# Kernel optimization log

Hardware: AMD Instinct MI355X
Metric: run time of the kernel (lower is better)

The kernel has to match this reference:

```python
import math
import jax
import jax.numpy as jnp
from jax import lax

D_MODEL = 1024
BATCH = 16
SEQ = 2048
DEPTH = 4

F32 = jnp.float32
MEM_LEN = 256
HEAD_DIM = 64
BLOCK = 128
SWA_HEADS = 8
SWA_KV_HEADS = 2
WINDOW = 128
S5_WIDTH = 512
S5_GROUP = 16
S5_GROUPS = S5_WIDTH // S5_GROUP
S5_STATE = 64
CONV_WIDTH = 512
CONV_K = 31
DIFF_HEADS = 4
DIFF_V_DIM = 2 * HEAD_DIM
CROSS_HEADS = 4
CROSS_HEAD_DIM = 128
CROSS_WIDTH = CROSS_HEADS * CROSS_HEAD_DIM
FFN_DIM = 2816
N_BRANCHES = 4

A_Q = SWA_HEADS * HEAD_DIM
A_KV = SWA_KV_HEADS * HEAD_DIM
D_QK = DIFF_HEADS * 2 * HEAD_DIM
D_V = DIFF_HEADS * DIFF_V_DIM
CONV_IN = 2 * CONV_WIDTH
GATE_COLS = N_BRANCHES * D_MODEL
MIX_IN = A_Q + 2 * A_KV + 2 * D_QK + D_V + S5_WIDTH + CONV_IN + GATE_COLS
MIX_SPLITS = (A_Q, A_Q + A_KV, A_Q + 2 * A_KV, A_Q + 2 * A_KV + D_QK, A_Q + 2 * A_KV + 2 * D_QK, A_Q + 2 * A_KV + 2 * D_QK + D_V, A_Q + 2 * A_KV + 2 * D_QK + D_V + S5_WIDTH, A_Q + 2 * A_KV + 2 * D_QK + D_V + S5_WIDTH + CONV_IN)

DEEPNORM_ALPHA = (2.0 * DEPTH) ** 0.25
DEEPNORM_BETA = (8.0 * DEPTH) ** -0.25
LN_EPS = 1e-5
NEG_INF = -1e30


def layer_norm(x, g, b):
    xf = x.astype(F32)
    mu = jnp.mean(xf, axis=-1, keepdims=True)
    var = jnp.mean(jnp.square(xf - mu), axis=-1, keepdims=True)
    return ((xf - mu) * lax.rsqrt(var + LN_EPS) * g.astype(F32) + b.astype(F32)).astype(x.dtype)


def alibi_slopes(n):
    return jnp.asarray([2.0 ** (-8.0 * (h + 1) / n) for h in range(n)], F32)


def swiglu_ffn(x, w_in, w_out):
    gate, up = jnp.split(x @ w_in, 2, axis=-1)
    return (jax.nn.silu(gate) * up) @ w_out


def swa_sink_attention(q, k, v, sinks):
    B, L = q.shape[0], q.shape[1]
    nb = L // BLOCK
    rep = SWA_HEADS // SWA_KV_HEADS
    qb = q.reshape(B, nb, BLOCK, SWA_KV_HEADS, rep, HEAD_DIM)

    def band(t):
        tb = t.reshape(B, nb, BLOCK, SWA_KV_HEADS, HEAD_DIM)
        tp = jnp.concatenate([jnp.zeros_like(tb[:, :1]), tb], axis=1)
        return jnp.concatenate([tp[:, :-1], tp[:, 1:]], axis=2)

    kb, vb = band(k), band(v)
    s = jnp.einsum('bnqgrd,bnkgd->bngrqk', qb.astype(F32), kb.astype(F32)) / math.sqrt(HEAD_DIM)
    blk = jnp.arange(nb)[:, None, None] * BLOCK
    qpos = blk + jnp.arange(BLOCK)[None, :, None]
    kpos = blk - BLOCK + jnp.arange(2 * BLOCK)[None, None, :]
    dist = qpos - kpos
    valid = (dist >= 0) & (dist < WINDOW) & (kpos >= 0)
    slopes = alibi_slopes(SWA_HEADS).reshape(SWA_KV_HEADS, rep)[None, None, :, :, None, None]
    s = s - slopes * dist.astype(F32)[None, :, None, None]
    s = jnp.where(valid[None, :, None, None], s, NEG_INF)
    sink = sinks.astype(F32).reshape(SWA_KV_HEADS, rep)[None, None, :, :, None, None]
    m = jnp.maximum(jnp.max(s, axis=-1, keepdims=True), sink)
    p = jnp.exp(s - m)
    p = p / (jnp.sum(p, axis=-1, keepdims=True) + jnp.exp(sink - m))
    o = jnp.einsum('bngrqk,bnkgd->bnqgrd', p.astype(v.dtype), vb)
    return o.reshape(B, L, A_Q)


def s5_ssm(u, a_re, a_im, log_step, b_re, b_im, c_re, c_im, d_skip, glu_w, glu_b):
    B, L = u.shape[0], u.shape[1]
    uf = u.astype(F32).reshape(B, L, S5_GROUPS, S5_GROUP)
    step = jnp.exp(log_step.astype(F32))[:, None]
    ar, ai = a_re.astype(F32), a_im.astype(F32)
    mag = jnp.exp(ar * step)
    abar_r, abar_i = mag * jnp.cos(ai * step), mag * jnp.sin(ai * step)
    den = ar * ar + ai * ai
    nr, ni = abar_r - 1.0, abar_i
    coef_r = (nr * ar + ni * ai) / den
    coef_i = (ni * ar - nr * ai) / den
    br, bi = b_re.astype(F32), b_im.astype(F32)
    bbar_r = coef_r[..., None] * br - coef_i[..., None] * bi
    bbar_i = coef_r[..., None] * bi + coef_i[..., None] * br
    bu_r = jnp.einsum('blgc,gpc->blgp', uf, bbar_r)
    bu_i = jnp.einsum('blgc,gpc->blgp', uf, bbar_i)
    a_r = jnp.broadcast_to(abar_r[None, None], (1, L, S5_GROUPS, S5_STATE))
    a_i = jnp.broadcast_to(abar_i[None, None], (1, L, S5_GROUPS, S5_STATE))

    def combine(e1, e2):
        a1r, a1i, b1r, b1i = e1
        a2r, a2i, b2r, b2i = e2
        return (a1r * a2r - a1i * a2i, a1r * a2i + a1i * a2r,
                a2r * b1r - a2i * b1i + b2r, a2r * b1i + a2i * b1r + b2i)

    _, _, xr, xi = lax.associative_scan(combine, (a_r, a_i, bu_r, bu_i), axis=1)
    y = jnp.einsum('gcp,blgp->blgc', c_re.astype(F32), xr) - jnp.einsum('gcp,blgp->blgc', c_im.astype(F32), xi)
    y = y.reshape(B, L, S5_WIDTH) + d_skip.astype(F32) * uf.reshape(B, L, S5_WIDTH)
    y = jax.nn.gelu(y).astype(u.dtype)
    return y * jax.nn.sigmoid(y @ glu_w + glu_b)


def conformer_conv(h, conv_w, conv_b, ln_g, ln_b):
    val, gate = jnp.split(h, 2, axis=-1)
    g = val * jax.nn.sigmoid(gate)
    y = lax.conv_general_dilated(g, conv_w[:, None, :], window_strides=(1,), padding=[(CONV_K - 1, 0)],
                                 dimension_numbers=('NWC', 'WIO', 'NWC'), feature_group_count=CONV_WIDTH)
    y = layer_norm(y + conv_b, ln_g, ln_b)
    return jax.nn.silu(y)


def diff_attention(q, k, v, lam, norm_g, lambda_init):
    B, L = q.shape[0], q.shape[1]
    nb = L // BLOCK
    kf = k.astype(F32).reshape(B, L, DIFF_HEADS, 2, HEAD_DIM)
    vh = v.reshape(B, L, DIFF_HEADS, DIFF_V_DIM)
    qblocks = jnp.moveaxis(q.reshape(B, nb, BLOCK, DIFF_HEADS, 2, HEAD_DIM), 1, 0)
    slopes = alibi_slopes(DIFF_HEADS)[None, :, None, None, None]
    kpos = jnp.arange(L)

    def one_block(args):
        qb, n = args
        s = jnp.einsum('bqhcd,bkhcd->bhcqk', qb.astype(F32), kf) / math.sqrt(HEAD_DIM)
        qpos = n * BLOCK + jnp.arange(BLOCK)
        dist = qpos[:, None] - kpos[None, :]
        s = jnp.where(dist >= 0, s - slopes * dist.astype(F32), NEG_INF)
        p = jax.nn.softmax(s, axis=-1)
        w = p[:, :, 0] - lam * p[:, :, 1]
        return jnp.einsum('bhqk,bkhe->bqhe', w.astype(v.dtype), vh)

    o = lax.map(one_block, (qblocks, jnp.arange(nb)))
    o = jnp.moveaxis(o, 0, 1).reshape(B, L, DIFF_HEADS, DIFF_V_DIM).astype(F32)
    o = o * lax.rsqrt(jnp.mean(o * o, axis=-1, keepdims=True) + LN_EPS) * norm_g.astype(F32) * (1.0 - lambda_init)
    return o.astype(v.dtype).reshape(B, L, D_V)


def hybrid_mixer(x, w_in, swa_sinks, swa_proj, s5_a_re, s5_a_im, s5_log_step, s5_b_re, s5_b_im, s5_c_re, s5_c_im,
                 s5_d, s5_glu_w, s5_glu_b, s5_proj, conv_w, conv_b, conv_ln_g, conv_ln_b, conv_proj,
                 diff_lq1, diff_lk1, diff_lq2, diff_lk2, diff_norm_g, diff_proj, w_out, lambda_init):
    B, L = x.shape[0], x.shape[1]
    h = x @ w_in
    aq, ak, av, dq, dk, dv, su, cu, gl = jnp.split(h, MIX_SPLITS, axis=-1)
    gates = jax.nn.sigmoid(gl).reshape(B, L, N_BRANCHES, D_MODEL)
    y_a = swa_sink_attention(aq, ak, av, swa_sinks) @ swa_proj
    y_b = s5_ssm(su, s5_a_re, s5_a_im, s5_log_step, s5_b_re, s5_b_im, s5_c_re, s5_c_im, s5_d, s5_glu_w, s5_glu_b) @ s5_proj
    y_c = conformer_conv(cu, conv_w, conv_b, conv_ln_g, conv_ln_b) @ conv_proj
    lam = (jnp.exp(jnp.sum(diff_lq1.astype(F32) * diff_lk1.astype(F32)))
           - jnp.exp(jnp.sum(diff_lq2.astype(F32) * diff_lk2.astype(F32))) + lambda_init)
    y_d = diff_attention(dq, dk, dv, lam, diff_norm_g, lambda_init) @ diff_proj
    merged = gates[:, :, 0] * y_a + gates[:, :, 1] * y_b + gates[:, :, 2] * y_c + gates[:, :, 3] * y_d
    return merged @ w_out


def cross_attention(x, mem_n, wq, wkv, wo):
    B, L = x.shape[0], x.shape[1]
    M = mem_n.shape[1]
    q = (x @ wq).reshape(B, L, CROSS_HEADS, CROSS_HEAD_DIM)
    k, v = jnp.split(mem_n @ wkv, 2, axis=-1)
    k = k.reshape(B, M, CROSS_HEADS, CROSS_HEAD_DIM)
    v = v.reshape(B, M, CROSS_HEADS, CROSS_HEAD_DIM)
    s = jnp.einsum('bqhe,bmhe->bhqm', q.astype(F32), k.astype(F32)) / math.sqrt(CROSS_HEAD_DIM)
    p = jax.nn.softmax(s, axis=-1)
    o = jnp.einsum('bhqm,bmhe->bqhe', p.astype(v.dtype), v).reshape(B, L, CROSS_WIDTH)
    return o @ wo


def setup_inputs(seed: int = 0) -> dict:
    key = jax.random.key(seed)
    keys = jax.random.split(key, 64)
    counter = [0]

    def nk():
        counter[0] += 1
        return keys[counter[0] - 1]

    def nrm(shape, scale):
        return scale * jax.random.normal(nk(), shape, F32)

    def gain(shape):
        return 1.0 + nrm(shape, 0.02)

    Ld, D, F = DEPTH, D_MODEL, FFN_DIM
    G, P, C = S5_GROUPS, S5_STATE, S5_GROUP
    inputs = {}
    inputs['x'] = nrm((BATCH, SEQ, D), 1.0)
    inputs['mem'] = nrm((BATCH, MEM_LEN, D), 1.0)
    inputs['ffn1_w_in'] = nrm((Ld, D, 2 * F), D ** -0.5)
    inputs['ffn1_w_out'] = nrm((Ld, F, D), DEEPNORM_BETA * F ** -0.5)
    inputs['ffn1_ln_g'] = gain((Ld, D))
    inputs['ffn1_ln_b'] = nrm((Ld, D), 0.02)
    inputs['mix_w_in'] = nrm((Ld, D, MIX_IN), D ** -0.5)
    inputs['swa_sinks'] = nrm((Ld, SWA_HEADS), 1.0)
    inputs['swa_proj'] = nrm((Ld, A_Q, D), A_Q ** -0.5)
    inputs['s5_a_re'] = -0.5 + nrm((Ld, G, P), 0.01)
    inputs['s5_a_im'] = math.pi * jnp.arange(P, dtype=F32) + nrm((Ld, G, P), 0.01)
    inputs['s5_log_step'] = jax.random.uniform(nk(), (Ld, G), F32, math.log(1e-3), math.log(1e-1))
    inputs['s5_b_re'] = nrm((Ld, G, P, C), (2.0 * C) ** -0.5)
    inputs['s5_b_im'] = nrm((Ld, G, P, C), (2.0 * C) ** -0.5)
    inputs['s5_c_re'] = nrm((Ld, G, C, P), (2.0 * P) ** -0.5)
    inputs['s5_c_im'] = nrm((Ld, G, C, P), (2.0 * P) ** -0.5)
    inputs['s5_d'] = nrm((Ld, S5_WIDTH), 1.0)
    inputs['s5_glu_w'] = nrm((Ld, S5_WIDTH, S5_WIDTH), S5_WIDTH ** -0.5)
    inputs['s5_glu_b'] = nrm((Ld, S5_WIDTH), 0.02)
    inputs['s5_proj'] = nrm((Ld, S5_WIDTH, D), S5_WIDTH ** -0.5)
    inputs['conv_w'] = nrm((Ld, CONV_K, CONV_WIDTH), CONV_K ** -0.5)
# ... rest of the reference not shown
```

## Files before the change

kernel.hip:

```cpp
#include <hip/hip_runtime.h>
#include <hip/hip_cooperative_groups.h>
#include <cstdio>
#include <cstring>
namespace cg = cooperative_groups;

typedef _Float16 hf;
typedef _Float16 h8 __attribute__((ext_vector_type(8)));
typedef _Float16 h4 __attribute__((ext_vector_type(4)));
typedef short s4v __attribute__((ext_vector_type(4)));
typedef float f4 __attribute__((ext_vector_type(4)));

constexpr int NTOK = 32768, SEQ = 2048, FFN = 2816;
constexpr int LDS_BYTES = 140 * 1024;
constexpr int CTL_OFF = 136 * 1024;
constexpr float LOG2E = 1.4426950408889634f;
constexpr float DN_ALPHA = 1.681792830507429f;

struct Params {
  const float* in[45];
  float* out;
  hf *x16, *w1in, *w1out, *wmix, *pswa, *ps5, *pconv, *pdiff, *glu, *wout, *wq, *wo, *wkv, *kvc, *memn;
  hf *aq, *akv, *dq, *dk, *dv, *su, *cu, *s5tmp, *convout, *swo, *dfo;
  unsigned* counters;
  unsigned pad_;
  unsigned pad2_;
};

extern __shared__ __attribute__((aligned(16))) unsigned char smem[];
__device__ __forceinline__ int tidx() { int t = __builtin_amdgcn_workitem_id_x(); asm volatile("" : "+v"(t)); return t; }
typedef const __attribute__((address_space(4))) Params* KP;
__device__ __forceinline__ KP getp() {
  volatile __attribute__((address_space(3))) unsigned* s = (volatile __attribute__((address_space(3))) unsigned*)(smem + 136 * 1024 + 16);
  const unsigned lo = __builtin_amdgcn_readfirstlane(s[0]), hi = __builtin_amdgcn_readfirstlane(s[1]);
  unsigned long long v = ((unsigned long long)hi << 32) | lo;
  asm volatile("" : "+s"(v));
  return (KP)v;
}

#define XB_TMO      128
#define XB_XCNT(j)  (256  + 64 * (j))
#define XB_XSUB(j)  (1280 + 64 * (j))
#define XB_XGEN(j)  (2304 + 64 * (j))
#define XB_TOP      3328
#define XB_TOPGEN   3392
#define XB_SPIN_CAP (1u << 20)
__device__ __forceinline__ unsigned xb_ld(unsigned* p)              { return __hip_atomic_load(p, __ATOMIC_RELAXED, __HIP_MEMORY_SCOPE_AGENT); }
__device__ __forceinline__ unsigned xb_add(unsigned* p, unsigned v) { return __hip_atomic_fetch_add(p, v, __ATOMIC_RELAXED, __HIP_MEMORY_SCOPE_AGENT); }
__device__ __forceinline__ unsigned xb_xcc_id() { return (unsigned)__builtin_amdgcn_s_getreg((3 << 11) | 20) & 0xFu; }
#define XB_SPIN(cond, bar) do { unsigned _sp = 0; while (cond) { __builtin_amdgcn_s_sleep(1); \
    if ((++_sp & 255u) == 0u) { if (xb_ld(&(bar)[XB_TMO])) break; if (_sp > XB_SPIN_CAP) { atomicAdd(&(bar)[XB_TMO], 1u); break; } } } } while (0)
__device__ __forceinline__ void xcd_barrier_complete(unsigned* bar, unsigned x, unsigned& nloc, unsigned& nx) {
  const unsigned G = gridDim.x;
  unsigned sum, cnt, mine, sp = 0u;
  for (;;) {
    sum = 0u; cnt = 0u; mine = 0u;
#pragma unroll
    for (unsigned j = 0; j < 16; ++j) { const unsigned c = xb_ld(&bar[XB_XCNT(j)]); sum += c; cnt += (c > 0u) ? 1u : 0u; mine = (j == x) ? c : mine; }
    if (sum == G) break;
    __builtin_amdgcn_s_sleep(1);
    if ((++sp & 255u) == 0u) { if (xb_ld(&bar[XB_TMO])) break; if (sp > XB_SPIN_CAP) { atomicAdd(&bar[XB_TMO], 1u); break; } }
  }
  nloc = mine > 0u ? mine : 1u; nx = cnt > 0u ? cnt : 1u;
}
__device__ __forceinline__ void gbar() {
  asm volatile("s_waitcnt vmcnt(0)" ::: "memory");
  __syncthreads();
  if (tidx() == 0) {
    unsigned* bar = getp()->counters;
    volatile __attribute__((address_space(3))) unsigned* st = (volatile __attribute__((address_space(3))) unsigned*)(smem + 136 * 1024 + 32);
    const unsigned x = xb_xcc_id();
    __builtin_amdgcn_s_waitcnt(0);
    unsigned nloc = st[0], nx = st[1];
    if (nloc == 0u) { xcd_barrier_complete(bar, x, nloc, nx); st[0] = nloc; st[1] = nx; }
    const unsigned old = xb_add(&bar[XB_XSUB(x)], 1u);
    const unsigned gen = old / nloc;
// ... 53 lines not shown
#define GSA(b, h) (((b)*2 + (h)) * HTB)
#define GSB(b, h) ((4 + (b)*2 + (h)) * HTB)
#define STAGE(bufoff, gbase, ld) do { _Pragma("unroll") for (int _i = 0; _i < 2; ++_i) \
    __builtin_amdgcn_global_load_lds((const unsigned*)((const char*)(gbase) + (unsigned)((sR[_i] * (ld) + sC[_i]) * 2)), (LAS unsigned*)(lds + (bufoff) + ldsw + _i * 8192), 16, 0, 0); } while (0)
#define LDA(dst, b, h) do { _Pragma("unroll") for (int m = 0; m < 4; ++m) _Pragma("unroll") for (int k = 0; k < 2; ++k) dst[m][k] = *(const LAS h8*)(lds + GSA(b, h) + aoff + m * 2048 + k * 1024); } while (0)
#define LDB(dst, b, h) do { _Pragma("unroll") for (int n = 0; n < 2; ++n) _Pragma("unroll") for (int k = 0; k < 2; ++k) dst[n][k] = *(const LAS h8*)(lds + GSB(b, h) + boff + n * 2048 + k * 1024); } while (0)
#define MMA(ai, bj, At_, Bt_) do { __builtin_amdgcn_s_setprio(1); _Pragma("unroll") for (int m = 0; m < 4; ++m) _Pragma("unroll") for (int n = 0; n < 2; ++n) _Pragma("unroll") for (int k = 0; k < 2; ++k) \
      acc[ai][bj][m][n] = __builtin_amdgcn_mfma_f32_16x16x32_f16(Bt_[n][k], At_[m][k], acc[ai][bj][m][n], 0, 0, 0); \
    __builtin_amdgcn_s_setprio(0); } while (0)
#define WAIT_V(n) asm volatile("s_waitcnt vmcnt(" #n ")" ::: "memory")
#define WAIT_L(n) asm volatile("s_waitcnt lgkmcnt(" #n ")" ::: "memory")
#define BAR __builtin_amdgcn_s_barrier()
#define SCHED __builtin_amdgcn_sched_barrier(0)
#define ZERO_ACC _Pragma("unroll") for (int a = 0; a < 2; ++a) _Pragma("unroll") for (int b = 0; b < 2; ++b) _Pragma("unroll") for (int m = 0; m < 4; ++m) _Pragma("unroll") for (int n = 0; n < 2; ++n) acc[a][b][m][n] = (f4){0.f, 0.f, 0.f, 0.f}
  f4 acc[2][2][4][2];
  ZERO_ACC;
  h8 At[4][2], B0[2][2], B1[2][2];
  { const size_t hA = (size_t)HALFT * cur.lda * 2, hB = (size_t)HALFT * cur.ldb * 2;
    STAGE(GSB(0, 0), cur.B, cur.ldb); STAGE(GSB(0, 1), cur.B + hB, cur.ldb); STAGE(GSA(0, 0), cur.A, cur.lda); STAGE(GSA(0, 1), cur.A + hA, cur.lda);
    if (wr == 1) BAR;
    WAIT_V(2); BAR;
    STAGE(GSB(1, 0), cur.B + kstep, cur.ldb); STAGE(GSA(1, 0), cur.A + kstep, cur.lda); STAGE(GSB(1, 1), cur.B + hB + kstep, cur.ldb);
    WAIT_V(6); BAR; }
#pragma unroll 1
  for (;;) {
    const bool has_next = prov(ui + 1, nxt);
    if (!has_next) nxt = cur;
    const int nt = cur.nt;
    const size_t hA = (size_t)HALFT * cur.lda * 2;
#pragma unroll 1
    for (int t = 0; t < nt; t += 2) {
      const bool last = (t + 2 >= nt);
      const char* a1 = cur.A + (size_t)(t + 1) * kstep + hA;
      const char* a2 = last ? nxt.A : cur.A + (size_t)(t + 2) * kstep;
      const char* b2 = last ? nxt.B : cur.B + (size_t)(t + 2) * kstep;
      const int lda2 = last ? nxt.lda : cur.lda, ldb2 = last ? nxt.ldb : cur.ldb;
      const size_t hA2 = (size_t)HALFT * lda2 * 2, hB2 = (size_t)HALFT * ldb2 * 2;
      LDB(B0, 0, 0); LDB(B1, 0, 1); SCHED; LDA(At, 0, 0); STAGE(GSA(1, 1), a1, cur.lda);
      WAIT_V(8); WAIT_L(0); BAR; MMA(0, 0, At, B0); MMA(0, 1, At, B1); BAR; SCHED;
      LDA(At, 0, 1); STAGE(GSB(0, 0), b2, ldb2); STAGE(GSB(0, 1), b2 + hB2, ldb2); STAGE(GSA(0, 0), a2, lda2);
      WAIT_V(8); WAIT_L(0); BAR; MMA(1, 0, At, B0); MMA(1, 1, At, B1); BAR; SCHED;
      LDB(B0, 1, 0); LDB(B1, 1, 1); SCHED; LDA(At, 1, 0); STAGE(GSA(0, 1), a2 + hA2, lda2);
      WAIT_V(8); WAIT_L(0); BAR; MMA(0, 0, At, B0); MMA(0, 1, At, B1); BAR; SCHED;
      LDA(At, 1, 1); STAGE(GSB(1, 0), b2 + kstep, ldb2); STAGE(GSB(1, 1), b2 + hB2 + kstep, ldb2); STAGE(GSA(1, 0), a2 + kstep, lda2);
      WAIT_V(8); WAIT_L(0); BAR; MMA(1, 0, At, B0); MMA(1, 1, At, B1); BAR; SCHED;
    }
    if (wr == 0) BAR;
    epi(acc, cur, wr, wc, fr, fq);
    ZERO_ACC;
    if (!has_next) break;
    cur = nxt; ++ui;
    if (wr == 1) BAR;
  }
  __syncthreads();
#undef GSA
#undef GSB
#undef STAGE
#undef LDA
#undef LDB
#undef MMA
#undef ZERO_ACC
}

#define EPI_ARGS const f4 (&acc)[2][2][4][2], const GU& d, int wr, int wc, int fr, int fq
#define EPI_ROWS _Pragma("unroll") for (int ai = 0; ai < 2; ++ai) _Pragma("unroll") for (int m = 0; m < 4; ++m)
#define EPI_COLS _Pragma("unroll") for (int bj = 0; bj < 2; ++bj) _Pragma("unroll") for (int n = 0; n < 2; ++n)
#define AINL __attribute__((always_inline))

__device__ __forceinline__ float sigmoidf_(float x) { return __builtin_amdgcn_rcpf(1.0f + __builtin_amdgcn_exp2f(-1.4426950408889634f * x)); }
__device__ __forceinline__ h4 cvt4(f4 v) { h4 r; r[0] = (hf)v[0]; r[1] = (hf)v[1]; r[2] = (hf)v[2]; r[3] = (hf)v[3]; return r; }
__device__ __forceinline__ h8 cvt8(f4 a, f4 b) { h8 r; r[0] = (hf)a[0]; r[1] = (hf)a[1]; r[2] = (hf)a[2]; r[3] = (hf)a[3]; r[4] = (hf)b[0]; r[5] = (hf)b[1]; r[6] = (hf)b[2]; r[7] = (hf)b[3]; return r; }
#define EPI_BJ _Pragma("unroll") for (int bj = 0; bj < 2; ++bj)
__device__ __forceinline__ void set_gu(GU& d, const hf* A, int lda, const hf* B, int ldb, int K, int brow, int bcol, int aux) {
  d.A = (const char*)(A + (size_t)brow * lda); d.B = (const char*)(B + (size_t)bcol * ldb); d.lda = lda; d.ldb = ldb; d.nt = K / BK; d.brow = brow; d.bcol = bcol; d.aux = aux;
}

__device__ __forceinline__ void phase_ffn_a(KP p, const hf* w_in, bool with_kv) {
  hf* hidden = p->aq; hf* kvc = p->kvc;
  const hf* x16 = p->x16; const hf* memn = p->memn; const hf* wkv = p->wkv;
  const int nA = 128 * 22, total = nA + (with_kv ? 256 : 0);
  gemm_stream([&](int i, GU& d) AINL -> bool {
      const int L = i * (int)gridDim.x + (int)blockIdx.x; if (L >= total) return false;
      if (L < nA) {
        int wgid = (int)L; const int q = nA / 8, off = wgid / 8, xcd = wgid % 8; wgid = xcd * q + off;
        const int nig = 8 * 22, gid = wgid / nig, fm = gid * 8, pm = fm + ((wgid % nig) % 8), pn = (wgid % nig) / 8;
        set_gu(d, x16, 1024, w_in, 1024, 1024, pm * 256, pn * 256, 0);
      } else {
        const int t = (int)L - nA, l = t >> 6, pm = (t & 63) >> 2, pn = t & 3;
        set_gu(d, memn, 1024, wkv + (size_t)l * 1024 * 1024, 1024, 1024, pm * 256, pn * 256, 1 + l);
      }
      return true; },
    [&](EPI_ARGS) AINL {
      if (d.aux == 0) {
        EPI_ROWS { const long row = d.brow + ai * 128 + wr * 64 + m * 16 + fr;
          f4 v[2];
          _Pragma("unroll") for (int n = 0; n < 2; ++n) { const f4 g = acc[ai][0][m][n], u = acc[ai][1][m][n];
            _Pragma("unroll") for (int j = 0; j < 4; ++j) v[n][j] = g[j] * sigmoidf_(g[j]) * u[j]; }
          *(h8*)(hidden + row * FFN + (d.bcol >> 1) + wc * 32 + fq * 8) = cvt8(v[0], v[1]); }
      } else {
        hf* dst = kvc + (size_t)(d.aux - 1) * 4096 * 1024;
        EPI_ROWS { const long row = d.brow + ai * 128 + wr * 64 + m * 16 + fr;
          EPI_BJ { *(h8*)(dst + row * 1024 + d.bcol + bj * 128 + wc * 32 + fq * 8) = cvt8(acc[ai][bj][m][0], acc[ai][bj][m][1]); } }
      } });
}

__device__ __forceinline__ void phase_resid(KP p, const hf* A, int lda, const hf* Wt, int K, float scale) {
  hf* y16 = p->s5tmp; const hf* res = p->x16;
  gemm_stream([&](int i, GU& d) AINL -> bool { int pm, pn; if (!tile_order(i, 128, 4, pm, pn)) return false; set_gu(d, A, lda, Wt, K, K, pm * 256, pn * 256, 0); return true; },
    [&](EPI_ARGS) AINL {
      EPI_ROWS { const long row = d.brow + ai * 128 + wr * 64 + m * 16 + fr;
        EPI_BJ { const long o = row * 1024 + d.bcol + bj * 128 + wc * 32 + fq * 8;
          const h8 r = *(const h8*)(res + o); f4 v0 = acc[ai][bj][m][0], v1 = acc[ai][bj][m][1];
          _Pragma("unroll") for (int j = 0; j < 4; ++j) { v0[j] = DN_ALPHA * (float)r[j] + scale * v0[j]; v1[j] = DN_ALPHA * (float)r[4 + j] + scale * v1[j]; }
          *(h8*)(y16 + o) = cvt8(v0, v1); } } });
}

__device__ __forceinline__ void phase_mix_a(KP p) {
  gemm_stream([&](int i, GU& d) AINL -> bool { int pm, pn; if (!tile_order(i, 128, 15, pm, pn)) return false; KP q = getp(); set_gu(d, q->x16, 1024, q->wmix, 1024, 1024, pm * 256, pn * 256, pn); return true; },
    [&](EPI_ARGS) AINL {
      const int pn = d.aux; hf* dst; int ldc, coff; KP q = getp();
      if (pn < 2) { dst = q->aq; ldc = 512; coff = pn * 256; }
      else if (pn == 2) { dst = q->akv; ldc = 256; coff = 0; }
      else if (pn < 5) { dst = q->dq; ldc = 512; coff = (pn - 3) * 256; }
      else if (pn < 7) { dst = q->dk; ldc = 512; coff = (pn - 5) * 256; }
      else if (pn < 9) { dst = q->dv; ldc = 512; coff = (pn - 7) * 256; }
      else if (pn < 11) { dst = q->su; ldc = 512; coff = (pn - 9) * 256; }
      else { dst = q->cu; ldc = 1024; coff = (pn - 11) * 256; }
      EPI_ROWS { const long row = d.brow + ai * 128 + wr * 64 + m * 16 + fr;
        EPI_BJ { *(h8*)(dst + row * ldc + coff + bj * 128 + wc * 32 + fq * 8) = cvt8(acc[ai][bj][m][0], acc[ai][bj][m][1]); } } });
}

__device__ __forceinline__ void phase_plain(const hf* A, int lda, const hf* Wt, int K, hf* dst, int ldc, int nM, int nN) {
  gemm_stream([&](int i, GU& d) AINL -> bool { int pm, pn; if (!tile_order(i, nM, nN, pm, pn)) return false; set_gu(d, A, lda, Wt, K, K, pm * 256, pn * 256, 0); return true; },
    [&](EPI_ARGS) AINL {
      EPI_ROWS { const long row = d.brow + ai * 128 + wr * 64 + m * 16 + fr;
        EPI_BJ { *(h8*)(dst + row * ldc + d.bcol + bj * 128 + wc * 32 + fq * 8) = cvt8(acc[ai][bj][m][0], acc[ai][bj][m][1]); } } });
}

__device__ __forceinline__ void phase_s5_glu(KP p, int l) {
  const float* gb = p->in[18] + l * 512; const hf* y = p->s5tmp; hf* dst = p->su; const hf* glu = p->glu;
  gemm_stream([&](int i, GU& d) AINL -> bool { int pm, pn; if (!tile_order(i, 128, 2, pm, pn)) return false; set_gu(d, y, 512, glu, 512, 512, pm * 256, pn * 256, 0); return true; },
    [&](EPI_ARGS) AINL {
      EPI_ROWS { const long row = d.brow + ai * 128 + wr * 64 + m * 16 + fr;
        EPI_BJ { const int col = d.bcol + bj * 128 + wc * 32 + fq * 8;
          const h8 yy = *(const h8*)(y + row * 512 + col); const f4 b0 = *(const f4*)(gb + col), b1 = *(const f4*)(gb + col + 4); f4 v0 = acc[ai][bj][m][0], v1 = acc[ai][bj][m][1];
          _Pragma("unroll") for (int j = 0; j < 4; ++j) { v0[j] = (float)yy[j] * sigmoidf_(v0[j] + b0[j]); v1[j] = (float)yy[4 + j] * sigmoidf_(v1[j] + b1[j]); }
          *(h8*)(dst + row * 512 + col) = cvt8(v0, v1); } } });
}

__device__ __forceinline__ void phase_merge(KP p) {
  gemm_stream([&](int idx, GU& d) AINL -> bool {
      const int it = idx >> 3, s = idx & 7, i = s >> 1; int pm, pn; if (!tile_order(it, 128, 4, pm, pn)) return false;
      KP q = getp();
      if ((s & 1) == 0) set_gu(d, q->x16, 1024, q->wmix + (size_t)(3840 + i * 1024) * 1024, 1024, 1024, pm * 256, pn * 256, s);
      else { const hf* A = i == 0 ? q->swo : i == 1 ? q->su : i == 2 ? q->convout : q->dfo; const hf* W = i == 0 ? q->pswa : i == 1 ? q->ps5 : i == 2 ? q->pconv : q->pdiff;
        set_gu(d, A, 512, W, 512, 512, pm * 256, pn * 256, s); }
      return true; },
    [&](EPI_ARGS) AINL {
      const int s = d.aux; KP q = getp(); hf* gbuf = q->dk; hf* merged = q->cu;
      if ((s & 1) == 0) {
        EPI_ROWS { const long row = d.brow + ai * 128 + wr * 64 + m * 16 + fr;
          EPI_BJ { f4 v0 = acc[ai][bj][m][0], v1 = acc[ai][bj][m][1]; _Pragma("unroll") for (int j = 0; j < 4; ++j) { v0[j] = sigmoidf_(v0[j]); v1[j] = sigmoidf_(v1[j]); }
            *(h8*)(gbuf + row * 1024 + d.bcol + bj * 128 + wc * 32 + fq * 8) = cvt8(v0, v1); } }
      } else {
        EPI_ROWS { const long row = d.brow + ai * 128 + wr * 64 + m * 16 + fr;
          EPI_BJ { const long o = row * 1024 + d.bcol + bj * 128 + wc * 32 + fq * 8;
            const h8 g = *(const h8*)(gbuf + o); f4 v0 = acc[ai][bj][m][0], v1 = acc[ai][bj][m][1];
            _Pragma("unroll") for (int j = 0; j < 4; ++j) { v0[j] *= (float)g[j]; v1[j] *= (float)g[4 + j]; }
            if (s > 1) { const h8 mo = *(const h8*)(merged + o); _Pragma("unroll") for (int j = 0; j < 4; ++j) { v0[j] += (float)mo[j]; v1[j] += (float)mo[4 + j]; } }
// ... 33 lines not shown
      s += (v[i][0] + v[i][1]) + (v[i][2] + v[i][3]); }
    const float mu = wave_sum(s) * (1.0f / 1024.0f);
    float q = 0.f;
    for (int i = 0; i < 4; ++i) for (int j = 0; j < 4; ++j) { const float d = v[i][j] - mu; q += d * d; }
    const float rs = rsqrtf(wave_sum(q) * (1.0f / 1024.0f) + 1e-5f);
    for (int i = 0; i < 4; ++i) { f4 o; for (int j = 0; j < 4; ++j) o[j] = (v[i][j] - mu) * rs * gg[i][j] + bb[i][j];
      if (dst32) *(f4*)(dst32 + (long)r * 1024 + i * 256 + lane * 4) = o;
      *(h4*)(dst16 + (long)r * 1024 + i * 256 + lane * 4) = cvt4(o); }
  }
}

__device__ __forceinline__ void conv_w_job(const float* __restrict__ src, int ld, int K, hf* __restrict__ dst, int NBk  , int mode, int coloff) {
  float* tile = (float*)smem;
  const int nkb = K / 64, total = NBk * nkb, tid = tidx();
  for (int u = blockIdx.x; u < total; u += gridDim.x) {
    const int nb = u / nkb, kb = u % nkb;
    int c0;
    if (mode == 0) c0 = coloff + nb * 64;
    else { const int j = nb >> 2, sub = nb & 3; c0 = (sub < 2) ? (j * 128 + sub * 64) : (FFN + j * 128 + (sub - 2) * 64); }
    __syncthreads();
    for (int h = 0; h < 2; ++h) { const int kk = (tid >> 4) + h * 32, c4 = tid & 15;
      const f4 v = *(const f4*)(src + (long)(kb * 64 + kk) * ld + c0 + c4 * 4);
      for (int j = 0; j < 4; ++j) tile[kk * 65 + c4 * 4 + j] = v[j]; }
    __syncthreads();
    { const int n = tid >> 3, k8 = tid & 7; h8 o;
      const int rho = n & 31, ii = rho & 15, ns = (n & 32) + 8 * (ii >> 2) + 4 * (rho >> 4) + (ii & 3);
      for (int j = 0; j < 8; ++j) o[j] = (hf)tile[(k8 * 8 + j) * 65 + ns];
      *(h8*)(dst + (long)(nb * 64 + n) * K + kb * 64 + k8 * 8) = o; }
  }
}

__device__ __forceinline__ void convert_ffn(KP p, const float* w_in, const float* w_out, hf* din, hf* dout) {
  conv_w_job(w_in, 2 * FFN, 1024, din, 88, 1, 0);
  conv_w_job(w_out, 1024, FFN, dout, 16, 0, 0);
}
__device__ __forceinline__ void convert_mix(KP p, int l) {
  conv_w_job(p->in[6] + (long)l * 1024 * 7936, 7936, 1024, p->wmix, 124, 0, 0);
  conv_w_job(p->in[8] + (long)l * 512 * 1024, 1024, 512, p->pswa, 16, 0, 0);
  conv_w_job(p->in[19] + (long)l * 512 * 1024, 1024, 512, p->ps5, 16, 0, 0);
  conv_w_job(p->in[24] + (long)l * 512 * 1024, 1024, 512, p->pconv, 16, 0, 0);
  conv_w_job(p->in[30] + (long)l * 512 * 1024, 1024, 512, p->pdiff, 16, 0, 0);
  conv_w_job(p->in[17] + (long)l * 512 * 512, 512, 512, p->glu, 8, 0, 0);
  conv_w_job(p->in[31] + (long)l * 1024 * 1024, 1024, 1024, p->wout, 16, 0, 0);
}
__device__ __forceinline__ void convert_cross(KP p, int l) {
  conv_w_job(p->in[36] + (long)l * 1024 * 512, 512, 1024, p->wq, 8, 0, 0);
  conv_w_job(p->in[38] + (long)l * 512 * 1024, 1024, 512, p->wo, 16, 0, 0);
}

__device__ __forceinline__ void phase_init(KP p) {
  { const long n4 = (long)NTOK * 1024 / 4; const f4* s = (const f4*)p->in[0]; h4* d = (h4*)p->x16;
    for (long i = (long)blockIdx.x * 512 + tidx(); i < n4; i += (long)gridDim.x * 512) d[i] = cvt4(s[i]); }
  ln_rows(p->in[1], p->in[34], p->in[35], nullptr, p->memn, 4096);
  convert_ffn(p, p->in[2], p->in[3], p->w1in, p->w1out);
  for (int l = 0; l < 4; ++l) conv_w_job(p->in[37] + (long)l * 1024 * 1024, 1024, 1024, p->wkv + (long)l * 1024 * 1024, 16, 0, 0);
}

__device__ __forceinline__ h4 trrd(const hf* q) { return __builtin_bit_cast(h4, __builtin_amdgcn_ds_read_tr16_b64_v4i16((__attribute__((address_space(3))) s4v*)q)); }

template <int DK, int DV, int KW, bool ALIBI, int MASK>
__device__ __forceinline__ void attn_core(const hf* __restrict__ Kg, long kstride, const hf* __restrict__ Vg, long vstride, int T0, int T1,
                                          const hf* __restrict__ Qw, long qstride, int kcol, int q0, float c1, float c2,
                                          f4 (&O)[2][DV / 16], float (&m)[2], float (&l)[2]) {
  constexpr int KSTR = KW + 8, VSTR = DV + 8, KCH = KW / 8, VCH = DV / 8, NKL = 64 * KCH / 512, NVL = 64 * VCH / 512;
  hf* Ks = (hf*)smem; hf* Vs = Ks + 64 * KSTR;
  const int tid = tidx(), lane = tid & 63, fr = lane & 15, fq = lane >> 4;
  h8 qf[2][DK / 32];
#pragma unroll
  for (int qs = 0; qs < 2; ++qs)
#pragma unroll
    for (int ks = 0; ks < DK / 32; ++ks) qf[qs][ks] = *(const h8*)(Qw + (long)(qs * 16 + fr) * qstride + ks * 32 + fq * 8);
  h8 kreg[NKL], vreg[NVL];
#pragma unroll
  for (int i = 0; i < NKL; ++i) { const int idx = tid + i * 512, r = idx / KCH, c = idx % KCH; kreg[i] = *(const h8*)(Kg + (long)(T0 * 64 + r) * kstride + c * 8); }
#pragma unroll
  for (int i = 0; i < NVL; ++i) { const int idx = tid + i * 512, r = idx / VCH, c = idx % VCH; vreg[i] = *(const h8*)(Vg + (long)(T0 * 64 + r) * vstride + c * 8); }
#pragma unroll 1
  for (int T = T0; T < T1; ++T) {
    __syncthreads();
#pragma unroll
    for (int i = 0; i < NKL; ++i) { const int idx = tid + i * 512, r = idx / KCH, c = idx % KCH; *(h8*)(Ks + r * KSTR + c * 8) = kreg[i]; }
#pragma unroll
    for (int i = 0; i < NVL; ++i) { const int idx = tid + i * 512, r = idx / VCH, c = idx % VCH; *(h8*)(Vs + r * VSTR + c * 8) = vreg[i]; }
    __syncthreads();
    if (T + 1 < T1) {
#pragma unroll
      for (int i = 0; i < NKL; ++i) { const int idx = tid + i * 512, r = idx / KCH, c = idx % KCH; kreg[i] = *(const h8*)(Kg + (long)((T + 1) * 64 + r) * kstride + c * 8); }
#pragma unroll
      for (int i = 0; i < NVL; ++i) { const int idx = tid + i * 512, r = idx / VCH, c = idx % VCH; vreg[i] = *(const h8*)(Vg + (long)((T + 1) * 64 + r) * vstride + c * 8); }
    }
    bool rel = true;
    if (MASK >= 1) rel = (T * 64 <= q0 + 31);
    if (MASK == 2) rel = rel && (T * 64 + 63 >= q0 - 127);
    if (rel) {
      f4 S[2][4];
#pragma unroll
      for (int kt = 0; kt < 4; ++kt) {
#pragma unroll
        for (int qs = 0; qs < 2; ++qs) S[qs][kt] = (f4){0.f, 0.f, 0.f, 0.f};
#pragma unroll
        for (int ks = 0; ks < DK / 32; ++ks) {
          const h8 kf = *(const h8*)(Ks + (kt * 16 + fr) * KSTR + kcol + ks * 32 + fq * 8);
#pragma unroll
          for (int qs = 0; qs < 2; ++qs) S[qs][kt] = __builtin_amdgcn_mfma_f32_16x16x32_f16(kf, qf[qs][ks], S[qs][kt], 0, 0, 0);
        }
      }
      h8 pf[2][2];
// ... 236 lines not shown
      for (int c = 0; c < 8; ++c) { a0[c] += (float)gv[c] * (float)wv[c]; a1[c] += (float)gv[c] * (float)wprev[c]; }
      wprev = wv;
    }
#pragma unroll
    for (int jj = 0; jj < 2; ++jj) {
      float s = 0.f;
#pragma unroll
      for (int c = 0; c < 8; ++c) s += jj ? a1[c] : a0[c];
      const float mu = wave_sum(s) * (1.0f / 512.0f);
      float q = 0.f;
#pragma unroll
      for (int c = 0; c < 8; ++c) { const float d = (jj ? a1[c] : a0[c]) - mu; q += d * d; }
      const float rs = rsqrtf(wave_sum(q) * (1.0f / 512.0f) + 1e-5f);
      h8 o;
#pragma unroll
      for (int c = 0; c < 8; ++c) { const float gg = c < 4 ? g0[c & 3] : g1[c & 3], bb = c < 4 ? c0[c & 3] : c1[c & 3];
        const float v = ((jj ? a1[c] : a0[c]) - mu) * rs * gg + bb; o[c] = (hf)(v * sigmoidf_(v)); }
      *(h8*)(p->convout + ((long)b * SEQ + t0 + w * 8 + jp * 2 + jj) * 512 + lane * 8) = o;
    }
  }
}

__device__ __forceinline__ void phase_mixers(KP p, int l, int cidx) {
  volatile int* ctl = (volatile int*)(smem + CTL_OFF);
  const int NS5 = 64, NDIFF = 1024, NSWA = 1024, NCONV = 512, TOTAL = NS5 + NDIFF + NSWA + NCONV;
  for (;;) {
    __syncthreads();
    if (tidx() == 0) *ctl = (int)atomicAdd(p->counters + cidx, 1u);
    __syncthreads();
    const int it = *ctl;
    if (it >= TOTAL) break;
    if (it < NS5) s5_unit(p, l, it);
    else if (it < NS5 + NDIFF) diff_unit(p, l, it - NS5);
    else if (it < NS5 + NDIFF + NSWA) swa_unit(p, l, it - NS5 - NDIFF);
    else conv_unit(p, l, it - NS5 - NDIFF - NSWA);
  }
}
__device__ __forceinline__ void phase_cross_attn(KP p, int l) {
  for (int u = blockIdx.x; u < 512; u += gridDim.x) { __syncthreads(); cross_unit(p, l, u); }
}

__global__ void __launch_bounds__(512) fwd_megakernel(Params pv) {
  cg::grid_group grid = cg::this_grid();
  if (tidx() == 0) { const unsigned long long kp = (unsigned long long)__builtin_amdgcn_kernarg_segment_ptr();
    volatile __attribute__((address_space(3))) unsigned* s = (volatile __attribute__((address_space(3))) unsigned*)(smem + 136 * 1024 + 16);
    s[0] = (unsigned)kp; s[1] = (unsigned)(kp >> 32); s[4] = 0u; s[5] = 0u; }
  __syncthreads();
  if (tidx() == 0) (void)xb_add(&getp()->counters[XB_XCNT(xb_xcc_id())], 1u);
  phase_init(getp());
  grid.sync();
#pragma unroll 1
  for (int j = 0; j < 8; ++j) {
    const int l = j >> 1, second = j & 1;
    phase_ffn_a(getp(), getp()->w1in, j == 0);
    gbar();
    phase_resid(getp(), getp()->aq, FFN, getp()->w1out, FFN, 0.5f);
    gbar();
    ln_rows16(getp()->s5tmp, getp()->in[second ? 43 : 4] + l * 1024, getp()->in[second ? 44 : 5] + l * 1024, j == 7 ? getp()->out : (float*)nullptr, getp()->x16, NTOK);
    if (!second) convert_mix(getp(), l);
    else if (l < 3) convert_ffn(getp(), getp()->in[2] + (long)(l + 1) * 1024 * 2 * FFN, getp()->in[3] + (long)(l + 1) * FFN * 1024, getp()->w1in, getp()->w1out);
    gbar();
    if (!second) {
      phase_mix_a(getp());
      gbar();
      phase_mixers(getp(), l, l);
      gbar();
      phase_s5_glu(getp(), l);
      gbar();
      phase_merge(getp());
      gbar();
      phase_resid(getp(), getp()->cu, 1024, getp()->wout, 1024, 1.0f);
      gbar();
      ln_rows16(getp()->s5tmp, getp()->in[32] + l * 1024, getp()->in[33] + l * 1024, (float*)nullptr, getp()->x16, NTOK);
      convert_cross(getp(), l);
      gbar();
      phase_plain(getp()->x16, 1024, getp()->wq, 1024, getp()->aq, 512, 128, 2);
      gbar();
      phase_cross_attn(getp(), l);
      gbar();
      phase_resid(getp(), getp()->dq, 512, getp()->wo, 512, 1.0f);
      gbar();
      ln_rows16(getp()->s5tmp, getp()->in[39] + l * 1024, getp()->in[40] + l * 1024, (float*)nullptr, getp()->x16, NTOK);
      convert_ffn(getp(), getp()->in[41] + (long)l * 1024 * 2 * FFN, getp()->in[42] + (long)l * FFN * 1024, getp()->w1in, getp()->w1out);
      gbar();
    }
  }
}

extern "C" void kernel_launch(void* const* d_in, const int* in_sizes, int n_in, void* d_out, int out_size, void* d_ws, size_t ws_size, hipStream_t stream) {
  Params p; memset(&p, 0, sizeof(p));
  for (int i = 0; i < 45; ++i) p.in[i] = (const float*)d_in[i];
  p.out = (float*)d_out;
  char* base = (char*)d_ws; size_t off = 0;
  auto carve = [&](size_t halves) { hf* r = (hf*)(base + off); off += (halves * 2 + 255) & ~(size_t)255; return r; };
  p.counters = (unsigned*)base; off = 16384;
  p.x16 = carve((size_t)NTOK * 1024);
  p.w1in = carve((size_t)5632 * 1024); p.w1out = carve((size_t)1024 * FFN);
  p.wmix = carve((size_t)7936 * 1024);
  p.pswa = carve(1024 * 512); p.ps5 = carve(1024 * 512); p.pconv = carve(1024 * 512); p.pdiff = carve(1024 * 512);
  p.glu = carve(512 * 512); p.wout = carve(1024 * 1024); p.wq = carve(512 * 1024); p.wo = carve(1024 * 512);
  p.wkv = carve((size_t)4 * 1024 * 1024); p.kvc = carve((size_t)4 * 4096 * 1024); p.memn = carve((size_t)4096 * 1024);
  p.aq = carve((size_t)NTOK * 512); p.akv = carve((size_t)NTOK * 256); p.dq = carve((size_t)NTOK * 512);
  p.dk = carve((size_t)NTOK * 512); p.dv = carve((size_t)NTOK * 512); p.su = carve((size_t)NTOK * 512); p.cu = carve((size_t)NTOK * 1024);
  p.s5tmp = carve((size_t)NTOK * 512); p.convout = carve((size_t)NTOK * 512);
  p.swo = carve((size_t)NTOK * 512); p.dfo = carve((size_t)NTOK * 512);
  static int grid_blocks = 0;
  if (!grid_blocks) {
    hipFuncSetAttribute((const void*)fwd_megakernel, hipFuncAttributeMaxDynamicSharedMemorySize, LDS_BYTES);
    int dev = 0, cus = 0, per_cu = 0;
    hipGetDevice(&dev);
    hipDeviceGetAttribute(&cus, hipDeviceAttributeMultiprocessorCount, dev);
    hipOccupancyMaxActiveBlocksPerMultiprocessor(&per_cu, fwd_megakernel, 512, LDS_BYTES);
    if (per_cu > 1) per_cu = 1;
    grid_blocks = cus * per_cu;
    if (grid_blocks <= 0) grid_blocks = 256;
  }
  (void)hipMemsetAsync(d_ws, 0, 16384, stream);
  void* args[] = {&p};
  hipError_t e = hipLaunchCooperativeKernel((const void*)fwd_megakernel, dim3(grid_blocks), dim3(512), args, LDS_BYTES, stream);
  if (e != hipSuccess) fprintf(stderr, "cooperative launch failed: %s (grid %d)\n", hipGetErrorString(e), grid_blocks);
}
```

Baseline: 10.62 ms.

## Fuse residual GEMM with LayerNorm via cross-block row statistics exchange

Residual-projection GEMMs now compute the DeepNorm residual in registers, publish per-row partial sums and sums of squares for their 256-column slice to a global stats buffer, and spin-wait on a per-row-block counter until all four column tiles of that row block have reported. They then apply LayerNorm in the epilogue and write x16 (and the fp32 output) directly. This removes a grid barrier, the s5tmp round trip, and the separate ln_rows16 pass for each of the four post-norm sites. FFN weights are double-buffered (wbin/wbout) so weight conversion can overlap without clobbering the buffers in use. The risks are spin-wait stalls if the four column tiles of a row block are not co-resident or are scheduled far apart, and a less stable variance computed as E[x^2]-mu^2.

```diff
diff --git a/kernel.hip b/kernel.hip
--- a/kernel.hip
+++ b/kernel.hip
@@ -19,8 +19,9 @@
 struct Params {
   const float* in[45];
   float* out;
-  hf *x16, *w1in, *w1out, *wmix, *pswa, *ps5, *pconv, *pdiff, *glu, *wout, *wq, *wo, *wkv, *kvc, *memn;
+  hf *x16, *w1in, *w1out, *wbin, *wbout, *wmix, *pswa, *ps5, *pconv, *pdiff, *glu, *wout, *wq, *wo, *wkv, *kvc, *memn;
   hf *aq, *akv, *dq, *dk, *dv, *su, *cu, *s5tmp, *convout, *swo, *dfo;
+  unsigned long long* xstat;
   unsigned* counters;
   unsigned pad_;
   unsigned pad2_;
@@ -180,6 +181,7 @@
     cur = nxt; ++ui;
     if (wr == 1) BAR;
   }
+  asm volatile("s_waitcnt vmcnt(0)" ::: "memory");
   __syncthreads();
 #undef GSA
 #undef GSB
@@ -190,7 +192,7 @@
 #undef ZERO_ACC
 }
 
-#define EPI_ARGS const f4 (&acc)[2][2][4][2], const GU& d, int wr, int wc, int fr, int fq
+#define EPI_ARGS f4 (&acc)[2][2][4][2], const GU& d, int wr, int wc, int fr, int fq
 #define EPI_ROWS _Pragma("unroll") for (int ai = 0; ai < 2; ++ai) _Pragma("unroll") for (int m = 0; m < 4; ++m)
 #define EPI_COLS _Pragma("unroll") for (int bj = 0; bj < 2; ++bj) _Pragma("unroll") for (int n = 0; n < 2; ++n)
 #define AINL __attribute__((always_inline))
@@ -243,6 +245,45 @@
           *(h8*)(y16 + o) = cvt8(v0, v1); } } });
 }
 
+__device__ __forceinline__ void phase_resid_ln(KP p, const hf* A, int lda, const hf* Wt, int K, float scale, const float* lng, const float* lnb, float* out32, int seq) {
+  hf* x16 = p->x16; unsigned long long* xs = p->xstat; unsigned* pcnt = p->counters + 4096;
+  gemm_stream([&](int i, GU& d) AINL -> bool { int pm, pn; if (!tile_order(i, 128, 4, pm, pn)) return false; set_gu(d, A, lda, Wt, K, K, pm * 256, pn * 256, pn); return true; },
+    [&](EPI_ARGS) AINL {
+      LAS float* P = (LAS float*)((LAS unsigned char*)smem + 131072);
+      const int tid = tidx();
+      EPI_ROWS { const int rl = ai * 128 + wr * 64 + m * 16 + fr; const long row = d.brow + rl; float s = 0.f, q = 0.f;
+        EPI_BJ { const long o = row * 1024 + d.bcol + bj * 128 + wc * 32 + fq * 8; const h8 r = *(const h8*)(x16 + o);
+          _Pragma("unroll") for (int j = 0; j < 4; ++j) { const float a0 = DN_ALPHA * (float)r[j] + scale * acc[ai][bj][m][0][j], a1 = DN_ALPHA * (float)r[4 + j] + scale * acc[ai][bj][m][1][j];
+            acc[ai][bj][m][0][j] = a0; acc[ai][bj][m][1][j] = a1; s += a0 + a1; q += a0 * a0 + a1 * a1; } }
+        s += __shfl_xor(s, 16); s += __shfl_xor(s, 32); q += __shfl_xor(q, 16); q += __shfl_xor(q, 32);
+        if (fq == 0) { P[(rl * 4 + wc) * 2] = s; P[(rl * 4 + wc) * 2 + 1] = q; } }
+      __syncthreads();
+      if (tid < 256) { float s = 0.f, q = 0.f; _Pragma("unroll") for (int w4 = 0; w4 < 4; ++w4) { s += P[(tid * 4 + w4) * 2]; q += P[(tid * 4 + w4) * 2 + 1]; }
+        const unsigned long long v = ((unsigned long long)__float_as_uint(q) << 32) | __float_as_uint(s);
+        __hip_atomic_store(xs + (long)(d.brow + tid) * 4 + d.aux, v, __ATOMIC_RELAXED, __HIP_MEMORY_SCOPE_AGENT); }
+      asm volatile("s_waitcnt vmcnt(0)" ::: "memory");
+      __syncthreads();
+      if (tid == 0) { unsigned* c = pcnt + (d.brow >> 8) * 16; __hip_atomic_fetch_add(c, 1u, __ATOMIC_RELAXED, __HIP_MEMORY_SCOPE_AGENT);
+        const unsigned target = 4u * (unsigned)(seq + 1); unsigned sp = 0;
+        while (__hip_atomic_load(c, __ATOMIC_RELAXED, __HIP_MEMORY_SCOPE_AGENT) < target) { __builtin_amdgcn_s_sleep(1); if (++sp > (1u << 22)) break; } }
+      asm volatile("s_waitcnt vmcnt(0)" ::: "memory");
+      __syncthreads();
+      if (tid < 256) { float s = 0.f, q = 0.f;
+        _Pragma("unroll") for (int pn = 0; pn < 4; ++pn) { const unsigned long long v = __hip_atomic_load(xs + (long)(d.brow + tid) * 4 + pn, __ATOMIC_RELAXED, __HIP_MEMORY_SCOPE_AGENT);
+          s += __uint_as_float((unsigned)v); q += __uint_as_float((unsigned)(v >> 32)); }
+        const float mu = s * (1.0f / 1024.0f), var = q * (1.0f / 1024.0f) - mu * mu;
+        P[tid * 2] = mu; P[tid * 2 + 1] = rsqrtf(var + 1e-5f); }
+      __syncthreads();
+      EPI_ROWS { const int rl = ai * 128 + wr * 64 + m * 16 + fr; const long row = d.brow + rl; const float mu = P[rl * 2], rs = P[rl * 2 + 1];
+        EPI_BJ { const int col = d.bcol + bj * 128 + wc * 32 + fq * 8; const long o = row * 1024 + col;
+          const f4 g0 = *(const f4*)(lng + col), g1 = *(const f4*)(lng + col + 4), b0 = *(const f4*)(lnb + col), b1 = *(const f4*)(lnb + col + 4); f4 v0, v1;
+          _Pragma("unroll") for (int j = 0; j < 4; ++j) { v0[j] = (acc[ai][bj][m][0][j] - mu) * rs * g0[j] + b0[j]; v1[j] = (acc[ai][bj][m][1][j] - mu) * rs * g1[j] + b1[j]; }
+          *(h8*)(x16 + o) = cvt8(v0, v1);
+          if (out32) { *(f4*)(out32 + o) = v0; *(f4*)(out32 + o + 4) = v1; } } }
+      __syncthreads();
+    });
+}
+
 __device__ __forceinline__ void phase_mix_a(KP p) {
   gemm_stream([&](int i, GU& d) AINL -> bool { int pm, pn; if (!tile_order(i, 128, 15, pm, pn)) return false; KP q = getp(); set_gu(d, q->x16, 1024, q->wmix, 1024, 1024, pm * 256, pn * 256, pn); return true; },
     [&](EPI_ARGS) AINL {
@@ -382,7 +423,7 @@
   { const long n4 = (long)NTOK * 1024 / 4; const f4* s = (const f4*)p->in[0]; h4* d = (h4*)p->x16;
     for (long i = (long)blockIdx.x * 512 + tidx(); i < n4; i += (long)gridDim.x * 512) d[i] = cvt4(s[i]); }
   ln_rows(p->in[1], p->in[34], p->in[35], nullptr, p->memn, 4096);
-  convert_ffn(p, p->in[2], p->in[3], p->w1in, p->w1out);
+  convert_ffn(p, p->in[2], p->in[3], p->wbin, p->wbout);
   for (int l = 0; l < 4; ++l) conv_w_job(p->in[37] + (long)l * 1024 * 1024, 1024, 1024, p->wkv + (long)l * 1024 * 1024, 16, 0, 0);
 }
 
@@ -725,13 +766,11 @@
 #pragma unroll 1
   for (int j = 0; j < 8; ++j) {
     const int l = j >> 1, second = j & 1;
-    phase_ffn_a(getp(), getp()->w1in, j == 0);
+    phase_ffn_a(getp(), second ? getp()->w1in : getp()->wbin, j == 0);
     gbar();
-    phase_resid(getp(), getp()->aq, FFN, getp()->w1out, FFN, 0.5f);
-    gbar();
-    ln_rows16(getp()->s5tmp, getp()->in[second ? 43 : 4] + l * 1024, getp()->in[second ? 44 : 5] + l * 1024, j == 7 ? getp()->out : (float*)nullptr, getp()->x16, NTOK);
+    phase_resid_ln(getp(), getp()->aq, FFN, second ? getp()->w1out : getp()->wbout, FFN, 0.5f, getp()->in[second ? 43 : 4] + l * 1024, getp()->in[second ? 44 : 5] + l * 1024, j == 7 ? getp()->out : (float*)nullptr, l * 4 + (second ? 3 : 0));
     if (!second) convert_mix(getp(), l);
-    else if (l < 3) convert_ffn(getp(), getp()->in[2] + (long)(l + 1) * 1024 * 2 * FFN, getp()->in[3] + (long)(l + 1) * FFN * 1024, getp()->w1in, getp()->w1out);
+    else if (l < 3) convert_ffn(getp(), getp()->in[2] + (long)(l + 1) * 1024 * 2 * FFN, getp()->in[3] + (long)(l + 1) * FFN * 1024, getp()->wbin, getp()->wbout);
     gbar();
     if (!second) {
       phase_mix_a(getp());
@@ -742,18 +781,14 @@
       gbar();
       phase_merge(getp());
       gbar();
-      phase_resid(getp(), getp()->cu, 1024, getp()->wout, 1024, 1.0f);
-      gbar();
-      ln_rows16(getp()->s5tmp, getp()->in[32] + l * 1024, getp()->in[33] + l * 1024, (float*)nullptr, getp()->x16, NTOK);
+      phase_resid_ln(getp(), getp()->cu, 1024, getp()->wout, 1024, 1.0f, getp()->in[32] + l * 1024, getp()->in[33] + l * 1024, (float*)nullptr, l * 4 + 1);
       convert_cross(getp(), l);
       gbar();
       phase_plain(getp()->x16, 1024, getp()->wq, 1024, getp()->aq, 512, 128, 2);
       gbar();
       phase_cross_attn(getp(), l);
       gbar();
-      phase_resid(getp(), getp()->dq, 512, getp()->wo, 512, 1.0f);
-      gbar();
-      ln_rows16(getp()->s5tmp, getp()->in[39] + l * 1024, getp()->in[40] + l * 1024, (float*)nullptr, getp()->x16, NTOK);
+      phase_resid_ln(getp(), getp()->dq, 512, getp()->wo, 512, 1.0f, getp()->in[39] + l * 1024, getp()->in[40] + l * 1024, (float*)nullptr, l * 4 + 2);
       convert_ffn(getp(), getp()->in[41] + (long)l * 1024 * 2 * FFN, getp()->in[42] + (long)l * FFN * 1024, getp()->w1in, getp()->w1out);
       gbar();
     }
@@ -766,9 +801,10 @@
   p.out = (float*)d_out;
   char* base = (char*)d_ws; size_t off = 0;
   auto carve = [&](size_t halves) { hf* r = (hf*)(base + off); off += (halves * 2 + 255) & ~(size_t)255; return r; };
-  p.counters = (unsigned*)base; off = 16384;
+  p.counters = (unsigned*)base; off = 32768;
   p.x16 = carve((size_t)NTOK * 1024);
   p.w1in = carve((size_t)5632 * 1024); p.w1out = carve((size_t)1024 * FFN);
+  p.wbin = carve((size_t)5632 * 1024); p.wbout = carve((size_t)1024 * FFN);
   p.wmix = carve((size_t)7936 * 1024);
   p.pswa = carve(1024 * 512); p.ps5 = carve(1024 * 512); p.pconv = carve(1024 * 512); p.pdiff = carve(1024 * 512);
   p.glu = carve(512 * 512); p.wout = carve(1024 * 1024); p.wq = carve(512 * 1024); p.wo = carve(1024 * 512);
@@ -777,6 +813,7 @@
   p.dk = carve((size_t)NTOK * 512); p.dv = carve((size_t)NTOK * 512); p.su = carve((size_t)NTOK * 512); p.cu = carve((size_t)NTOK * 1024);
   p.s5tmp = carve((size_t)NTOK * 512); p.convout = carve((size_t)NTOK * 512);
   p.swo = carve((size_t)NTOK * 512); p.dfo = carve((size_t)NTOK * 512);
+  p.xstat = (unsigned long long*)carve((size_t)NTOK * 4 * 4);
   static int grid_blocks = 0;
   if (!grid_blocks) {
     hipFuncSetAttribute((const void*)fwd_megakernel, hipFuncAttributeMaxDynamicSharedMemorySize, LDS_BYTES);
@@ -788,7 +825,7 @@
     grid_blocks = cus * per_cu;
     if (grid_blocks <= 0) grid_blocks = 256;
   }
-  (void)hipMemsetAsync(d_ws, 0, 16384, stream);
+  (void)hipMemsetAsync(d_ws, 0, 32768, stream);
   void* args[] = {&p};
   hipError_t e = hipLaunchCooperativeKernel((const void*)fwd_megakernel, dim3(grid_blocks), dim3(512), args, LDS_BYTES, stream);
   if (e != hipSuccess) fprintf(stderr, "cooperative launch failed: %s (grid %d)\n", hipGetErrorString(e), grid_blocks);
```

Result: faster. 10.36 ms (-2.4%).
